# Optimization experiments

Hardware: AMD Instinct MI355X
Metric: run time of the kernel (lower is better)

## Reference

```python
"""One layer of a hybrid autoregressive decoder trunk with two parallel token mixers merged by learned per-channel sigmoid gates (Griffin/Hawk-style merge), modulated by a per-sequence conditioning vector (adaLN shift/scale/gate).

Inputs:  x (BATCH, SEQ, D_MODEL) float32 residual stream, c (BATCH, D_MODEL) float32 conditioning vector, plus per-layer parameters stacked on a leading DEPTH axis.
Output:  (BATCH, SEQ, D_MODEL) updated residual stream.

Layer math:
  shift, scale, gate = split(silu(c) @ W_ada + b_ada)
  h = RMSNorm(x) * (1 + scale) + shift
  [q | k | v | z_attn | u_conv | z_conv | g] = h @ W_in          (single combined input projection)
  branch A: causal dilated sliding-window attention, 3 head groups with (window, dilation)
            = (128,1), (512,4), (2048,16), QK-RMSNorm, NoPE; group outputs combined per head
            slot by their softmax denominators; times silu(z_attn); projected to D_MODEL.
  branch B: Conformer conv module: GLU -> causal depthwise conv (31) -> LayerNorm -> swish,
            times silu(z_conv); pointwise projection to D_MODEL.
  merged = sigmoid(g_A) * y_A + sigmoid(g_B) * y_B ;  x <- x + gate * (merged @ W_out)
"""
import jax, jax.numpy as jnp
from jax import lax
import numpy as np

D_MODEL = 1024
BATCH = 8
SEQ = 4096
DEPTH = 1

HEAD_DIM = 64
DILATED_GROUPS = ((128, 1), (512, 4), (2048, 16))
N_GROUPS = 3
HEADS_PER_GROUP = 8
ATTN_HEADS = N_GROUPS * HEADS_PER_GROUP
ATTN_QKV_WIDTH = ATTN_HEADS * HEAD_DIM
ATTN_WIDTH = HEADS_PER_GROUP * HEAD_DIM
CONV_WIDTH = D_MODEL // 2
CONV_KERNEL = 31
N_BRANCHES = 2
NORM_EPS = 1e-6
SPLITS = (ATTN_QKV_WIDTH, ATTN_QKV_WIDTH, ATTN_QKV_WIDTH, ATTN_WIDTH, 2 * CONV_WIDTH, CONV_WIDTH, N_BRANCHES * D_MODEL)
IN_WIDTH = 1536 * 3 + 512 + 1024 + 512 + 2048


def rms_norm(x, w):
    xf = x.astype(jnp.float32)
    y = xf * lax.rsqrt(jnp.mean(xf * xf, axis=-1, keepdims=True) + NORM_EPS)
    return (y * w.astype(jnp.float32)).astype(x.dtype)


def layer_norm(x, w, b):
    xf = x.astype(jnp.float32)
    mu = jnp.mean(xf, axis=-1, keepdims=True)
    var = jnp.mean(jnp.square(xf - mu), axis=-1, keepdims=True)
    y = (xf - mu) * lax.rsqrt(var + NORM_EPS)
    return (y * w.astype(jnp.float32) + b.astype(jnp.float32)).astype(x.dtype)


def dilated_window_attention(q, k, v, window, dilation):
    """Causal dilated sliding window: query t attends keys t, t-d, t-2d, ..., t-window.
    q, k, v: (B, S, H, Dh). Returns out (B, S, H, Dh) float32 and log-denominator lse (B, S, H).
    Keys are gathered by stride: positions with equal t mod d form a subsequence on which the
    pattern is a contiguous window of n = window // d past positions, evaluated with banded
    128-wide blocks (current block + previous block)."""
    B, S, H, Dh = q.shape
    d = dilation
    n = window // dilation
    L = S // d
    nb = -(-L // n)
    Lp = nb * n

    def to_sub(t):
        t = t.reshape(B, L, d, H, Dh).transpose(0, 2, 1, 3, 4).reshape(B * d, L, H, Dh)
        return jnp.pad(t, ((0, 0), (0, Lp - L), (0, 0), (0, 0)))

    qs, ks, vs = to_sub(q), to_sub(k), to_sub(v)
    BD = B * d
    qb = qs.reshape(BD, nb, n, H, Dh)

    def band(t):
        tp = jnp.pad(t, ((0, 0), (n, 0), (0, 0), (0, 0))).reshape(BD, nb + 1, n, H, Dh)
        return jnp.concatenate([tp[:, :-1], tp[:, 1:]], axis=2)

    kb, vb = band(ks), band(vs)
    s = jnp.einsum('bnqhd,bnkhd->bnhqk', qb, kb).astype(jnp.float32)
    blk = jnp.arange(nb)[:, None, None]
    qi = jnp.arange(n)[None, :, None]
    kj = jnp.arange(2 * n)[None, None, :]
    dist = qi + n - kj
    valid = (dist >= 0) & (dist <= n) & (blk * n - n + kj >= 0)
    s = jnp.where(valid[None, :, None], s, -jnp.inf)
    m = jnp.max(s, axis=-1, keepdims=True)
    p = jnp.exp(s - m)
    denom = jnp.sum(p, axis=-1, keepdims=True)
    o = jnp.einsum('bnhqk,bnkhd->bnqhd', p, vb.astype(jnp.float32))
    o = o / denom.transpose(0, 1, 3, 2, 4)
    lse = (m + jnp.log(denom))[..., 0].transpose(0, 1, 3, 2)

    def from_sub(t):
        rest = t.shape[3:]
        t = t.reshape((B, d, Lp) + rest)[:, :, :L]
        t = jnp.moveaxis(t, 1, 2)
        return t.reshape((B, S) + rest)

    return from_sub(o), from_sub(lse)


def depthwise_causal_conv(u, w, b):
    C = u.shape[-1]
    y = lax.conv_general_dilated(u, w.astype(u.dtype)[:, None, :], window_strides=(1,),
                                 padding=((CONV_KERNEL - 1, 0),),
                                 dimension_numbers=('NWC', 'WIO', 'NWC'),
                                 feature_group_count=C)
    return y + b.astype(u.dtype)


def hybrid_layer(x, c, w_ada, b_ada, norm_w, w_in, b_gate, q_norm_w, k_norm_w,
                 w_attn_proj, conv_w, conv_b, conv_ln_w, conv_ln_b, w_conv_proj, w_out):
    B, S, D = x.shape
    ada = jax.nn.silu(c) @ w_ada + b_ada
    shift, scale, gate = jnp.split(ada, 3, axis=-1)
    h = rms_norm(x, norm_w) * (1 + scale[:, None, :]) + shift[:, None, :]

    proj = h @ w_in
    offsets = tuple(int(o) for o in np.cumsum(SPLITS)[:-1])
    q, k, v, z_attn, u_conv, z_conv, g = jnp.split(proj, offsets, axis=-1)

    q = rms_norm(q.reshape(B, S, N_GROUPS, HEADS_PER_GROUP, HEAD_DIM), q_norm_w) * (HEAD_DIM ** -0.5)
    k = rms_norm(k.reshape(B, S, N_GROUPS, HEADS_PER_GROUP, HEAD_DIM), k_norm_w)
    v = v.reshape(B, S, N_GROUPS, HEADS_PER_GROUP, HEAD_DIM)
    outs, lses = [], []
    for gi, (window, dilation) in enumerate(DILATED_GROUPS):
        o, lse = dilated_window_attention(q[:, :, gi], k[:, :, gi], v[:, :, gi], window, dilation)
        outs.append(o)
        lses.append(lse)
    o_all = jnp.stack(outs, axis=0)
    wts = jax.nn.softmax(jnp.stack(lses, axis=0), axis=0)
    attn = jnp.sum(wts[..., None] * o_all, axis=0).reshape(B, S, ATTN_WIDTH).astype(x.dtype)
    y_attn = (attn * jax.nn.silu(z_attn)) @ w_attn_proj

    a_half, b_half = jnp.split(u_conv, 2, axis=-1)
    glu = a_half * jax.nn.sigmoid(b_half)
    cv = depthwise_causal_conv(glu, conv_w, conv_b)
    cv = jax.nn.silu(layer_norm(cv, conv_ln_w, conv_ln_b))
    y_conv = (cv * jax.nn.silu(z_conv)) @ w_conv_proj

    g_attn, g_conv = jnp.split(g + b_gate, 2, axis=-1)
    merged = jax.nn.sigmoid(g_attn) * y_attn + jax.nn.sigmoid(g_conv) * y_conv
    return x + gate[:, None, :] * (merged @ w_out)


def setup_inputs(seed: int = 0) -> dict:
    key = jax.random.key(seed)
    ks = jax.random.split(key, 18)
    f32 = jnp.float32

    def nrm(k, shape, scale):
        return jax.random.normal(k, shape, f32) * scale

    return {
        "x": nrm(ks[0], (BATCH, SEQ, D_MODEL), 1.0),
        "c": nrm(ks[1], (BATCH, D_MODEL), 1.0),
        "w_ada": nrm(ks[2], (DEPTH, D_MODEL, 3 * D_MODEL), D_MODEL ** -0.5),
        "b_ada": nrm(ks[3], (DEPTH, 3 * D_MODEL), 0.02),
        "norm_w": 1.0 + nrm(ks[4], (DEPTH, D_MODEL), 0.02),
        "w_in": nrm(ks[5], (DEPTH, D_MODEL, IN_WIDTH), D_MODEL ** -0.5),
        "b_gate": nrm(ks[6], (DEPTH, N_BRANCHES * D_MODEL), 0.02),
        "q_norm_w": 1.0 + nrm(ks[7], (DEPTH, HEAD_DIM), 0.02),
        "k_norm_w": 1.0 + nrm(ks[8], (DEPTH, HEAD_DIM), 0.02),
        "w_attn_proj": nrm(ks[9], (DEPTH, ATTN_WIDTH, D_MODEL), ATTN_WIDTH ** -0.5),
        "conv_w": nrm(ks[10], (DEPTH, CONV_KERNEL, CONV_WIDTH), CONV_KERNEL ** -0.5),
        "conv_b": nrm(ks[11], (DEPTH, CONV_WIDTH), 0.02),
        "conv_ln_w": 1.0 + nrm(ks[12], (DEPTH, CONV_WIDTH), 0.02),
        "conv_ln_b": nrm(ks[13], (DEPTH, CONV_WIDTH), 0.02),
        "w_conv_proj": nrm(ks[14], (DEPTH, CONV_WIDTH, D_MODEL), CONV_WIDTH ** -0.5),
        "w_out": nrm(ks[15], (DEPTH, D_MODEL, D_MODEL), D_MODEL ** -0.5),
    }


def reference(x, c, w_ada, b_ada, norm_w, w_in, b_gate, q_norm_w, k_norm_w,
              w_attn_proj, conv_w, conv_b, conv_ln_w, conv_ln_b, w_conv_proj, w_out):
    for l in range(DEPTH):
        x = hybrid_layer(x, c, w_ada[l], b_ada[l], norm_w[l], w_in[l], b_gate[l],
                         q_norm_w[l], k_norm_w[l], w_attn_proj[l], conv_w[l], conv_b[l],
                         conv_ln_w[l], conv_ln_b[l], w_conv_proj[l], w_out[l])
    return x
```

## Files before the change

### kernel.hip

```cpp
#include <hip/hip_runtime.h>
#include <cstdio>
#include <cstdint>

namespace pg8 {
#define PG8_LAS __attribute__((address_space(3)))
typedef unsigned short bf16_t;
typedef short bf16x8 __attribute__((ext_vector_type(8)));
typedef float f32x4 __attribute__((ext_vector_type(4)));
typedef unsigned u32x4 __attribute__((ext_vector_type(4)));
constexpr int BM = 256, BK = 64, HALF = 128, HTB = HALF * BK * 2, STAGE_BYTES = 8 * HTB, NXCD = 8, WGM = 8;

__host__ __device__ __forceinline__ int lds_byte(int r, int c) { const int st = (r >> 4) * 2 + (c >> 5), rr = r & 15, cc = c & 31, ob = rr * 64 + cc * 2; return st * 1024 + (ob ^ (((ob >> 9) & 1) << 5)); }
__host__ __device__ __forceinline__ void stage_rc(int b, int& R, int& C) { const int st = b / 1024, sb = b % 1024, swz = sb ^ (((sb >> 9) & 1) << 5); R = (st >> 1) * 16 + swz / 64; C = (st & 1) * 32 + (swz % 64) / 2; }
__host__ __device__ __forceinline__ int perm32(int rho) { const int n = rho >> 4, i = rho & 15; return 8 * (i >> 2) + 4 * n + (i & 3); }

struct Unit { int pm, pn; };
struct Gemm { const bf16_t* A; const bf16_t* Bt; int M, N, K; };

struct StaticOrder {
    int nM, nN, nwg, G, c;
    __host__ __device__ void init(int M, int N, int G_, int c_) { nM = M / BM; nN = N / BM; nwg = nM * nN; G = G_; c = c_; }
    __host__ __device__ bool next(int i, Unit& u) const {
        const long L = (long)i * G + c; if (L >= nwg) return false;
        int wgid = (int)L; { const int q = nwg / NXCD, r = nwg % NXCD, xcd = wgid % NXCD, off = wgid / NXCD; wgid = (xcd < r ? xcd * (q + 1) : r * (q + 1) + (xcd - r) * q) + off; }
// ... 52 lines not shown
                for (int m = 0; m < 4; ++m) { bf16_t* dst = base + (size_t)(rowb + ai * HALF + m * 16) * 512 + col0;
#pragma unroll
                    for (int bj = 0; bj < 2; ++bj) { f32x4 a = acc[ai][bj][m][0], b = acc[ai][bj][m][1];
#pragma unroll
                        for (int i = 0; i < 4; ++i) { a[i] = a[i] * sigmoidf_(a[i]); b[i] = b[i] * sigmoidf_(b[i]); }
                        __builtin_nontemporal_store(pack8(a, b), (u32x4*)(dst + bj * HALF)); } }
        } else if (pn < 24) {
            const int col0 = (pn - 20) * HALF + wc * 32 + 8 * fq;
#pragma unroll
            for (int ai = 0; ai < 2; ++ai)
#pragma unroll
                for (int m = 0; m < 4; ++m) { bf16_t* dst = GLU + (size_t)(rowb + ai * HALF + m * 16) * 512 + col0;
                    f32x4 a0 = acc[ai][0][m][0], a1 = acc[ai][0][m][1]; const f32x4 b0 = acc[ai][1][m][0], b1 = acc[ai][1][m][1];
#pragma unroll
                    for (int i = 0; i < 4; ++i) { a0[i] = a0[i] * sigmoidf_(b0[i]); a1[i] = a1[i] * sigmoidf_(b1[i]); }
                    __builtin_nontemporal_store(pack8(a0, a1), (u32x4*)(dst)); }
        } else {
            const int lc0 = (pn - 26) * BM + wc * 64 + 16 * fq;
            f32x4 bv[2][2];
#pragma unroll
            for (int bj = 0; bj < 2; ++bj)
#pragma unroll
                for (int n = 0; n < 2; ++n) bv[bj][n] = *(const f32x4*)(bgate + lc0 + 8 * bj + 4 * n);
#pragma unroll
            for (int ai = 0; ai < 2; ++ai)
#pragma unroll
                for (int m = 0; m < 4; ++m) { unsigned char* dst = (unsigned char*)SG + (size_t)(rowb + ai * HALF + m * 16) * 2048 + lc0;
                    u32x4 w;
#pragma unroll
                    for (int bj = 0; bj < 2; ++bj) { f32x4 a = acc[ai][bj][m][0] + bv[bj][0], b = acc[ai][bj][m][1] + bv[bj][1];
                        unsigned wa = 0u, wb = 0u;
#pragma unroll
                        for (int i = 0; i < 4; ++i) { wa = __builtin_amdgcn_cvt_pk_u8_f32(sigmoidf_(a[i]) * 255.0f, i, wa); wb = __builtin_amdgcn_cvt_pk_u8_f32(sigmoidf_(b[i]) * 255.0f, i, wb); }
                        if (bj == 0) { w.x = wa; w.y = wb; } else { w.z = wa; w.w = wb; } }
                    __builtin_nontemporal_store(w, (u32x4*)dst); }
        }
    }
};
struct EpiMerge2 {
    static constexpr bool PERM = true, AFTER_DRAIN = false; static constexpr int MIDK = 8;
    const unsigned char* SG; bf16_t* OUT;
    __device__ __forceinline__ void mid(f32x4 (&acc)[2][2][4][2], const Unit& u, int wr, int wc, int fr, int fq) const {
        asm volatile("" : "+v"(fr), "+v"(fq));
        const int rowb = u.pm * BM + wr * 64 + fr, col0 = u.pn * BM + wc * 32 + 8 * fq;
        typedef unsigned u32x2 __attribute__((ext_vector_type(2)));
#pragma unroll
        for (int ai = 0; ai < 2; ++ai)
#pragma unroll
            for (int m = 0; m < 4; ++m) { const size_t row = (size_t)(rowb + ai * HALF + m * 16);
#pragma unroll
                for (int bj = 0; bj < 2; ++bj) {
                    const u32x2 ga = *(const u32x2*)(SG + row * 2048 + col0 + bj * HALF), gc = *(const u32x2*)(SG + row * 2048 + 1024 + col0 + bj * HALF);
                    f32x4& a = acc[ai][bj][m][0]; f32x4& b = acc[ai][bj][m][1];
#pragma unroll
                    for (int i = 0; i < 4; ++i) {
                        a[i] *= (float)((ga.x >> (8 * i)) & 255u) * __builtin_amdgcn_rcpf(fmaxf((float)((gc.x >> (8 * i)) & 255u), 0.5f));
                        b[i] *= (float)((ga.y >> (8 * i)) & 255u) * __builtin_amdgcn_rcpf(fmaxf((float)((gc.y >> (8 * i)) & 255u), 0.5f)); } }
                if (m & 1) asm volatile("" ::: "memory"); }
    }
    __device__ __forceinline__ void operator()(const f32x4 (&acc)[2][2][4][2], const Unit& u, int wr, int wc, int fr, int fq) const {
        asm volatile("" : "+v"(fr), "+v"(fq));
        const int rowb = u.pm * BM + wr * 64 + fr, col0 = u.pn * BM + wc * 32 + 8 * fq;
        typedef unsigned u32x2 __attribute__((ext_vector_type(2)));
#pragma unroll
        for (int ai = 0; ai < 2; ++ai) {
            u32x2 gw[4][2];
#pragma unroll
            for (int m = 0; m < 4; ++m)
#pragma unroll
                for (int bj = 0; bj < 2; ++bj) gw[m][bj] = *(const u32x2*)(SG + (size_t)(rowb + ai * HALF + m * 16) * 2048 + 1024 + col0 + bj * HALF);
#pragma unroll
            for (int m = 0; m < 4; ++m) { const size_t row = (size_t)(rowb + ai * HALF + m * 16);
#pragma unroll
                for (int bj = 0; bj < 2; ++bj) { const u32x2 g2 = gw[m][bj];
                    f32x4 a = acc[ai][bj][m][0], b = acc[ai][bj][m][1];
#pragma unroll
                    for (int i = 0; i < 4; ++i) { a[i] *= fmaxf((float)((g2.x >> (8 * i)) & 255u), 0.5f) * (1.0f / 255.0f); b[i] *= fmaxf((float)((g2.y >> (8 * i)) & 255u), 0.5f) * (1.0f / 255.0f); }
                    *(u32x4*)(OUT + row * 1024 + col0 + bj * HALF) = pack8(a, b); } }
        }
    }
};
struct EpiOut {
    static constexpr bool PERM = true, AFTER_DRAIN = false; static constexpr int MIDK = 0;
    const float* X; float* OUT; const float* ADA;
    __device__ __forceinline__ void operator()(const f32x4 (&acc)[2][2][4][2], const Unit& u, int wr, int wc, int fr, int fq) const {
        asm volatile("" : "+v"(fr), "+v"(fq));
        const int rowb = u.pm * BM + wr * 64 + fr, col0 = u.pn * BM + wc * 32 + 8 * fq; const int b = (u.pm * BM) >> 12;
        f32x4 gv[2][2];
#pragma unroll
        for (int bj = 0; bj < 2; ++bj)
#pragma unroll
            for (int n = 0; n < 2; ++n) gv[bj][n] = *(const f32x4*)(ADA + (size_t)b * 3072 + 2048 + col0 + bj * HALF + 4 * n);
#pragma unroll
        for (int ai = 0; ai < 2; ++ai) {
            f32x4 xv[4][2][2];
#pragma unroll
            for (int m = 0; m < 4; ++m) { const size_t off = (size_t)(rowb + ai * HALF + m * 16) * 1024 + col0;
#pragma unroll
                for (int bj = 0; bj < 2; ++bj)
#pragma unroll
                    for (int n = 0; n < 2; ++n) xv[m][bj][n] = *(const f32x4*)(X + off + bj * HALF + 4 * n); }
#pragma unroll
            for (int m = 0; m < 4; ++m) { const size_t off = (size_t)(rowb + ai * HALF + m * 16) * 1024 + col0;
#pragma unroll
                for (int bj = 0; bj < 2; ++bj)
#pragma unroll
                    for (int n = 0; n < 2; ++n) *(f32x4*)(OUT + off + bj * HALF + 4 * n) = xv[m][bj][n] + gv[bj][n] * acc[ai][bj][m][n]; }
        }
    }
};

template <class Epi, class Sched, bool ALIGN_EPI = false, bool SP2 = false>
__device__ __forceinline__ void gemm_phase(PG8_LAS unsigned char* lds, const Gemm g, const Sched& S, const Epi& E) {
    const int tid = threadIdx.x, wid = __builtin_amdgcn_readfirstlane(tid >> 6), lane = tid & 63, wr = wid >> 2, wc = wid & 3, fr = lane & 15, fq = lane >> 4;
    const int K = g.K, nt = K / BK;
    unsigned voffA[2], voffB[2];
#pragma unroll
    for (int i = 0; i < 2; ++i) { int R, C; stage_rc(tid * 16 + i * 8192, R, C); const int Rb = Epi::PERM ? ((R & ~31) + perm32(R & 31)) : R;
        voffA[i] = (unsigned)(R * K + C) * 2u; voffB[i] = (unsigned)(Rb * K + C) * 2u; }
    const size_t kstep = (size_t)(BK * 2);
    const size_t hstep = (size_t)HALF * K * 2;
    const size_t tstep = 2 * hstep;
    const unsigned ldsw = (unsigned)wid * 1024u;
    const int aoff = lds_byte(wr * 64 + fr, fq * 8), boff = lds_byte(wc * 32 + fr, fq * 8);
#define PG8_SA(b, h) (((b) * 2 + (h)) * HTB)
#define PG8_SB(b, h) ((4 + (b) * 2 + (h)) * HTB)
#define PG8_STAGE(bufoff, gbase, voff) do { _Pragma("unroll") for (int _i = 0; _i < 2; ++_i) \
        __builtin_amdgcn_global_load_lds((const unsigned*)((const char*)(gbase) + (voff)[_i]), (PG8_LAS unsigned*)(lds + (bufoff) + ldsw + _i * 8192), 16, 0, 0); } while (0)
#define PG8_LDA(dst, b, h) do { _Pragma("unroll") for (int m = 0; m < 4; ++m) _Pragma("unroll") for (int k = 0; k < 2; ++k) dst[m][k] = *(const PG8_LAS bf16x8*)(lds + PG8_SA(b, h) + aoff + m * 2048 + k * 1024); } while (0)
#define PG8_LDB(dst, b, h) do { _Pragma("unroll") for (int n = 0; n < 2; ++n) _Pragma("unroll") for (int k = 0; k < 2; ++k) dst[n][k] = *(const PG8_LAS bf16x8*)(lds + PG8_SB(b, h) + boff + n * 2048 + k * 1024); } while (0)
#define PG8_MMA(ai, bj, At, Bt) do { __builtin_amdgcn_s_setprio(1); _Pragma("unroll") for (int m = 0; m < 4; ++m) _Pragma("unroll") for (int n = 0; n < 2; ++n) _Pragma("unroll") for (int k = 0; k < 2; ++k) \
        acc[ai][bj][m][n] = __builtin_amdgcn_mfma_f32_16x16x32_bf16(Bt[n][k], At[m][k], acc[ai][bj][m][n], 0, 0, 0); __builtin_amdgcn_s_setprio(0); } while (0)
#define PG8_WAIT_V(n) asm volatile("s_waitcnt vmcnt(" #n ")" ::: "memory")
#define PG8_WAIT_L(n) asm volatile("s_waitcnt lgkmcnt(" #n ")" ::: "memory")
#define PG8_BAR __builtin_amdgcn_s_barrier()
#define PG8_SCHED __builtin_amdgcn_sched_barrier(0)
    Unit cur, nxt; int ui = 0;
    if (!S.next(0, cur)) return;
    f32x4 acc[2][2][4][2];
#pragma unroll
    for (int a = 0; a < 2; ++a)
#pragma unroll
        for (int b = 0; b < 2; ++b)
#pragma unroll
            for (int m = 0; m < 4; ++m)
#pragma unroll
                for (int n = 0; n < 2; ++n) acc[a][b][m][n] = (f32x4){0.f, 0.f, 0.f, 0.f};
    bf16x8 At[4][2], B0[2][2], B1[2][2];
    const char* cA = (const char*)g.A + (size_t)cur.pm * tstep; const char* cB = (const char*)g.Bt + (size_t)cur.pn * tstep;
    S.a_ready(cur);
    if constexpr (SP2) {
        PG8_STAGE(PG8_SB(0, 0), cB, voffB); PG8_STAGE(PG8_SB(0, 1), cB + hstep, voffB); PG8_STAGE(PG8_SA(0, 0), cA, voffA); PG8_STAGE(PG8_SA(0, 1), cA + hstep, voffA);
        if (wr == 1) PG8_BAR;
        PG8_WAIT_V(2); PG8_BAR;
        PG8_STAGE(PG8_SB(1, 0), cB + kstep, voffB); PG8_STAGE(PG8_SA(1, 0), cA + kstep, voffA); PG8_STAGE(PG8_SB(1, 1), cB + hstep + kstep, voffB);
        PG8_WAIT_V(6); PG8_BAR;
    } else {
        PG8_STAGE(PG8_SB(0, 0), cB, voffB); PG8_STAGE(PG8_SA(0, 0), cA, voffA); PG8_STAGE(PG8_SB(0, 1), cB + hstep, voffB); PG8_STAGE(PG8_SA(0, 1), cA + hstep, voffA);
        if (wr == 1) PG8_BAR;
        PG8_WAIT_V(4); PG8_BAR;
        PG8_STAGE(PG8_SB(1, 0), cB + kstep, voffB); PG8_STAGE(PG8_SA(1, 0), cA + kstep, voffA); PG8_STAGE(PG8_SB(1, 1), cB + hstep + kstep, voffB);
        PG8_WAIT_V(6); PG8_BAR;
    }
    for (;;) {
        const bool has_next = S.next(ui + 1, nxt);
        const char* nA = has_next ? (const char*)g.A + (size_t)nxt.pm * tstep : cA; const char* nB = has_next ? (const char*)g.Bt + (size_t)nxt.pn * tstep : cB;
        for (int t = 0; t < nt; t += 2) {
            const bool last = (t == nt - 2);
            const char* a1 = cA + (size_t)(t + 1) * kstep;
            const char* a2 = last ? nA : cA + (size_t)(t + 2) * kstep; const char* b2 = last ? nB : cB + (size_t)(t + 2) * kstep;
            const char* a3 = a2 + kstep; const char* b3 = b2 + kstep;
            if (last && has_next) S.a_ready(nxt);
            if constexpr (Epi::MIDK > 0) { if (t == Epi::MIDK) E.mid(acc, cur, wr, wc, fr, fq); }
            if constexpr (SP2) {
            PG8_LDB(B0, 0, 0); PG8_LDB(B1, 0, 1); PG8_SCHED; PG8_LDA(At, 0, 0); PG8_STAGE(PG8_SA(1, 1), a1 + hstep, voffA);
            PG8_WAIT_V(8); PG8_WAIT_L(0); PG8_BAR; PG8_MMA(0, 0, At, B0); PG8_MMA(0, 1, At, B1); PG8_BAR; PG8_SCHED;
            PG8_LDA(At, 0, 1); PG8_STAGE(PG8_SB(0, 0), b2, voffB); PG8_STAGE(PG8_SB(0, 1), b2 + hstep, voffB); PG8_STAGE(PG8_SA(0, 0), a2, voffA);
            PG8_WAIT_V(8); PG8_WAIT_L(0); PG8_BAR; PG8_MMA(1, 0, At, B0); PG8_MMA(1, 1, At, B1); PG8_BAR; PG8_SCHED;
            PG8_LDB(B0, 1, 0); PG8_LDB(B1, 1, 1); PG8_SCHED; PG8_LDA(At, 1, 0); PG8_STAGE(PG8_SA(0, 1), a2 + hstep, voffA);
            PG8_WAIT_V(8); PG8_WAIT_L(0); PG8_BAR; PG8_MMA(0, 0, At, B0); PG8_MMA(0, 1, At, B1); PG8_BAR; PG8_SCHED;
            PG8_LDA(At, 1, 1); PG8_STAGE(PG8_SB(1, 0), b3, voffB); PG8_STAGE(PG8_SB(1, 1), b3 + hstep, voffB); PG8_STAGE(PG8_SA(1, 0), a3, voffA);
            PG8_WAIT_V(8); PG8_WAIT_L(0); PG8_BAR; PG8_MMA(1, 0, At, B0); PG8_MMA(1, 1, At, B1); PG8_BAR; PG8_SCHED;
            } else {
            PG8_LDB(B0, 0, 0); PG8_SCHED; PG8_LDA(At, 0, 0); PG8_STAGE(PG8_SA(1, 1), a1 + hstep, voffA);
            PG8_WAIT_L(8); PG8_BAR; PG8_WAIT_L(0); PG8_MMA(0, 0, At, B0); PG8_BAR; PG8_SCHED;
            PG8_LDB(B1, 0, 1); PG8_STAGE(PG8_SB(0, 0), b2, voffB);
            PG8_BAR; PG8_WAIT_L(0); PG8_MMA(0, 1, At, B1); PG8_BAR;
            PG8_LDA(At, 0, 1); PG8_STAGE(PG8_SA(0, 0), a2, voffA);
            PG8_BAR; PG8_WAIT_L(0); PG8_MMA(1, 0, At, B0); PG8_BAR; PG8_SCHED;
            PG8_STAGE(PG8_SB(0, 1), b2 + hstep, voffB);
// ... 89 lines not shown
__device__ __forceinline__ unsigned xb_add(unsigned* p, unsigned v) { return __hip_atomic_fetch_add(p, v, __ATOMIC_RELAXED, __HIP_MEMORY_SCOPE_AGENT); }
__device__ __forceinline__ unsigned xb_xcc_id() { return (unsigned)__builtin_amdgcn_s_getreg((3 << 11) | 20) & 0xFu; }
#define XB_SPIN(cond, bar) do { unsigned _sp = 0; while (cond) { __builtin_amdgcn_s_sleep(1); \
    if ((++_sp & 255u) == 0u) { if (xb_ld(&(bar)[XB_TMO])) break; if (_sp > XB_SPIN_CAP) { atomicAdd(&(bar)[XB_TMO], 1u); break; } } } } while (0)
struct XcdBarrier { unsigned* bar; unsigned x; volatile LAS unsigned* st; };
__device__ __forceinline__ XcdBarrier xcd_barrier_post(unsigned* bar, volatile LAS unsigned* st) {
    XcdBarrier b; b.bar = bar; b.x = xb_xcc_id(); b.st = st;
    if (threadIdx.x == 0) (void)xb_add(&bar[XB_XCNT(b.x)], 1u);
    return b;
}
__device__ __forceinline__ void xcd_barrier_complete(unsigned* bar, unsigned x, unsigned& nloc, unsigned& nx) {
    const unsigned G = gridDim.x * gridDim.y * gridDim.z;
    unsigned sum, cnt, mine, sp = 0u;
    for (;;) {
        sum = 0u; cnt = 0u; mine = 0u;
#pragma unroll
        for (unsigned j = 0; j < 16; ++j) { const unsigned c = xb_ld(&bar[XB_XCNT(j)]); sum += c; cnt += (c > 0u) ? 1u : 0u; mine = (j == x) ? c : mine; }
        if (sum == G) break;
        __builtin_amdgcn_s_sleep(1);
        if ((++sp & 255u) == 0u) { if (xb_ld(&bar[XB_TMO])) break; if (sp > XB_SPIN_CAP) { atomicAdd(&bar[XB_TMO], 1u); break; } }
    }
    nloc = mine > 0u ? mine : 1u; nx = cnt > 0u ? cnt : 1u;
}
__device__ __forceinline__ void xcd_barrier(const XcdBarrier& b) {
    asm volatile("s_waitcnt vmcnt(0)" ::: "memory");
    __syncthreads();
    if (threadIdx.x == 0) {
        unsigned* bar = b.bar;
        __builtin_amdgcn_s_waitcnt(0);
        unsigned nloc = b.st[0], nx = b.st[1];
        if (nloc == 0u) { xcd_barrier_complete(bar, b.x, nloc, nx); b.st[0] = nloc; b.st[1] = nx; }
        const unsigned old = xb_add(&bar[XB_XSUB(b.x)], 1u);
        const unsigned gen = old / nloc;
        if (old + 1u == (gen + 1u) * nloc) {
            __builtin_amdgcn_fence(__ATOMIC_RELEASE, "agent");
            asm volatile("s_waitcnt vmcnt(0)" ::: "memory");
            const unsigned og = xb_add(&bar[XB_TOP], 1u);
            const unsigned tg = og / nx;
            if (og + 1u == (tg + 1u) * nx) xb_add(&bar[XB_TOPGEN], 1u);
            else XB_SPIN(xb_ld(&bar[XB_TOPGEN]) == tg, bar);
            __builtin_amdgcn_fence(__ATOMIC_ACQUIRE, "agent");
            xb_add(&bar[XB_XGEN(b.x)], 1u);
            asm volatile("s_waitcnt vmcnt(0)" ::: "memory");
        } else {
            XB_SPIN(xb_ld(&bar[XB_XGEN(b.x)]) == gen, bar);
            __builtin_amdgcn_fence(__ATOMIC_ACQUIRE, "agent");
            asm volatile("s_waitcnt vmcnt(0)" ::: "memory");
        }
    }
    __syncthreads();
}

__device__ __forceinline__ float wave_sum(float v) {
#pragma unroll
    for (int o = 1; o < 64; o <<= 1) v += __shfl_xor(v, o);
    return v;
}
__device__ __forceinline__ unsigned f2bf(float f) { unsigned u = __builtin_bit_cast(unsigned, f); return (u + 0x7fffu + ((u >> 16) & 1u)) >> 16; }
__device__ __forceinline__ unsigned pk2(float lo, float hi) { return f2bf(lo) | (f2bf(hi) << 16); }

__device__ __forceinline__ int win_phys(int n0) {
    if (n0 < 4608) { const int reg = n0 / 1536, c = n0 - reg * 1536, head = c >> 6, dh = (c >> 5) & 1; return (reg * 6 + (head >> 2)) * 256 + 128 * dh + 32 * (head & 3); }
    if (n0 >= 5120 && n0 < 6144) { const int c = n0 - 5120, half = c >> 9, cc = c & 511; return (20 + (cc >> 7)) * 256 + 128 * half + (cc & 127); }
    return n0;
}
__device__ __forceinline__ int win_phys_g(int n) { const int c = n - 6656, cl = c & 255; return 6656 + (c & ~255) + 128 * ((cl >> 3) & 1) + 32 * (cl >> 6) + 8 * ((cl >> 4) & 3) + (cl & 7); }
template <bool WIN>
__device__ __forceinline__ void p0_transpose_item(const float* W, int K, int N, bf16* WT, LAS float* scr, int item, int lane, int ldt = 0) {
    if (ldt == 0) ldt = K;
    const int nblk = N / 32, kb = item / nblk, nb = item % nblk, k0 = 64 * kb, n0 = 32 * nb;
    const int prow = WIN ? win_phys(n0) : n0;
#pragma unroll 8
    for (int i = 0; i < 32; ++i) { const int kk = 2 * i + (lane >> 5); scr[kk * 33 + (lane & 31)] = __builtin_nontemporal_load(W + (size_t)(k0 + kk) * N + n0 + (lane & 31)); }
    LDS_WAIT(); asm volatile("" ::: "memory");
    const int c = lane & 7;
#pragma unroll
    for (int j = 0; j < 4; ++j) { const int n = (lane >> 3) + 8 * j; const LAS float* s = scr + (8 * c) * 33 + n;
        v4u o; o.x = pk2(s[0 * 33], s[1 * 33]); o.y = pk2(s[2 * 33], s[3 * 33]); o.z = pk2(s[4 * 33], s[5 * 33]); o.w = pk2(s[6 * 33], s[7 * 33]);
        const int rown = (WIN && n0 >= 6656) ? win_phys_g(n0 + n) : prow + n;
        *(GAS v4u*)(WT + (size_t)rown * ldt + k0 + 8 * c) = o; }
    LDS_WAIT(); asm volatile("" ::: "memory");
}

template <bool WIN>
__device__ __forceinline__ void p0_transpose_item64(const float* W, int K, int N, bf16* WT, LAS float* scr, int item, int lane, int ldt = 0) {
    if (ldt == 0) ldt = K;
    const int nblk = N / 64, kb = item / nblk, nb = item % nblk, k0 = 64 * kb, n0 = 64 * nb;
#pragma unroll 4
    for (int i = 0; i < 16; ++i) { const int kk = 4 * i + (lane >> 4), c4 = 4 * (lane & 15);
        const f32x4 v = __builtin_nontemporal_load((const f32x4*)(W + (size_t)(k0 + kk) * N + n0 + c4));
        LAS float* d = scr + kk * 65 + c4; d[0] = v.x; d[1] = v.y; d[2] = v.z; d[3] = v.w; }
    LDS_WAIT(); asm volatile("" ::: "memory");
    const int c = lane & 7;
#pragma unroll
    for (int j = 0; j < 8; ++j) { const int n = (lane >> 3) + 8 * j; const LAS float* s = scr + (8 * c) * 65 + n;
        v4u o; o.x = pk2(s[0 * 65], s[1 * 65]); o.y = pk2(s[2 * 65], s[3 * 65]); o.z = pk2(s[4 * 65], s[5 * 65]); o.w = pk2(s[6 * 65], s[7 * 65]);
        const int nn = n0 + n; const int rown = !WIN ? nn : (nn >= 6656 ? win_phys_g(nn) : win_phys(nn & ~31) + (nn & 31));
        *(GAS v4u*)(WT + (size_t)rown * ldt + k0 + 8 * c) = o; }
    LDS_WAIT(); asm volatile("" ::: "memory");
}

struct Args { const float* in[16]; float* out; unsigned char* ws; int ph_lo, ph_hi; };
__device__ __forceinline__ int crow(int r, int hi) { return (r & 3) + 8 * (r >> 2) + 4 * hi; }
__device__ __forceinline__ s16x4 vtr(const LAS char* p) { typedef short v4i16_t __attribute__((ext_vector_type(4))); return __builtin_bit_cast(s16x4, __builtin_amdgcn_ds_read_tr16_b64_v4i16((LAS v4i16_t*)p)); }

__device__ __forceinline__ void glds16s(const void* sbase, unsigned voff, unsigned lds_dst) { unsigned keep;
    const unsigned long long sb = (unsigned long long)sbase;
    const unsigned lo = (unsigned)__builtin_amdgcn_readfirstlane((int)(unsigned)sb), hi = (unsigned)__builtin_amdgcn_readfirstlane((int)(unsigned)(sb >> 32));
    const unsigned long long sbu = ((unsigned long long)hi << 32) | lo;
    asm volatile("s_mov_b32 %0, m0\n\ts_mov_b32 m0, %3\n\ts_nop 4\n\tglobal_load_lds_dwordx4 %1, %2\n\ts_mov_b32 m0, %0" : "=&s"(keep) : "v"(voff), "s"(sbu), "s"(lds_dst) : "memory"); }
struct KTile { bf16x8 k[4]; };
struct VTile { v4u v[4]; };
__device__ __forceinline__ void load_k(KTile& T, const bf16* Kp, int row0, int r32, int hi) {
    const bf16* kr = Kp + (size_t)(row0 + r32) * HD + 8 * hi;
#pragma unroll
    for (int ks = 0; ks < 4; ++ks) T.k[ks] = *(const GAS bf16x8*)(kr + 16 * ks);
}
__device__ __forceinline__ void load_v(VTile& T, const bf16* Vp, int row0, int lane) {
#pragma unroll
    for (int i = 0; i < 4; ++i) { const int c = lane + 64 * i; T.v[i] = *(const GAS v4u*)(Vp + (size_t)(row0 + (c >> 3)) * HD + (c & 7) * 8); }
}
template <int TAU>
__device__ __forceinline__ void att_tile(const KTile& TK, const VTile& TV, const bf16x8 (&qf)[4], float& m, float& l, f32x16 (&o)[2], LAS char* vl, const LAS char* vrd, int lane, int r32, int hi) {
    f32x16 s = {};
#pragma unroll
    for (int ks = 0; ks < 4; ++ks) s = __builtin_amdgcn_mfma_f32_32x32x16_bf16(TK.k[ks], qf[ks], s, 0, 0, 0);
#pragma unroll
    for (int i = 0; i < 4; ++i) { const int c = lane + 64 * i, key = c >> 3, ch = c & 7; *(LAS v4u*)(vl + (ch >> 2) * 2048 + key * 64 + (ch & 3) * 16) = TV.v[i]; }
    if (TAU == 0) {
#pragma unroll
        for (int r = 0; r < 16; ++r) if (crow(r, hi) < r32) s[r] = -INFINITY;
    }
    if (TAU == 4) {
#pragma unroll
        for (int r = 0; r < 16; ++r) if (crow(r, hi) > r32) s[r] = -INFINITY;
    }
    float tm = fmaxf(fmaxf(s[0], s[1]), s[2]);
#pragma unroll
    for (int r = 3; r < 15; r += 2) tm = fmaxf(fmaxf(tm, s[r]), s[r + 1]);
    tm = fmaxf(tm, s[15]);
    tm = fmaxf(tm, __shfl_xor(tm, 32));
    if (__any(tm > m)) {
        const float mn = fmaxf(m, tm), al = __builtin_amdgcn_exp2f(m - mn);
        l *= al; o[0] = o[0] * al; o[1] = o[1] * al; m = mn;
    }
    float ps = 0.f;
#pragma unroll
    for (int r = 0; r < 16; ++r) { s[r] = __builtin_amdgcn_exp2f(s[r] - m); ps += s[r]; }
    l += ps;
    v4u pw0, pw1;
    pw0.x = cvt_pk_bf16(s[0], s[1]); pw0.y = cvt_pk_bf16(s[2], s[3]); pw0.z = cvt_pk_bf16(s[4], s[5]); pw0.w = cvt_pk_bf16(s[6], s[7]);
    pw1.x = cvt_pk_bf16(s[8], s[9]); pw1.y = cvt_pk_bf16(s[10], s[11]); pw1.z = cvt_pk_bf16(s[12], s[13]); pw1.w = cvt_pk_bf16(s[14], s[15]);
    const bf16x8 pf0 = __builtin_bit_cast(bf16x8, pw0), pf1 = __builtin_bit_cast(bf16x8, pw1);
    LDS_WAIT(); asm volatile("" ::: "memory");
#pragma unroll
    for (int d0 = 0; d0 < 2; ++d0) {
        const s16x4 a0 = vtr(vrd + d0 * 2048), a1 = vtr(vrd + d0 * 2048 + 512), a2 = vtr(vrd + d0 * 2048 + 1024), a3 = vtr(vrd + d0 * 2048 + 1536);
        const bf16x8 vf0 = (bf16x8){a0[0], a0[1], a0[2], a0[3], a1[0], a1[1], a1[2], a1[3]};
        const bf16x8 vf1 = (bf16x8){a2[0], a2[1], a2[2], a2[3], a3[0], a3[1], a3[2], a3[3]};
        o[d0] = __builtin_amdgcn_mfma_f32_32x32x16_bf16(vf0, pf0, o[d0], 0, 0, 0);
        o[d0] = __builtin_amdgcn_mfma_f32_32x32x16_bf16(vf1, pf1, o[d0], 0, 0, 0);
    }
    asm volatile("" ::: "memory");
}

__global__ void __launch_bounds__(NWAVES * 64, 2) mega_fwd(Args args) {
    extern __shared__ __attribute__((aligned(16))) unsigned char lds_raw[];
    LAS unsigned char* lds = (LAS unsigned char*)lds_raw;
    const int tid = threadIdx.x, lane = tid & 63, wave = __builtin_amdgcn_readfirstlane(tid >> 6);
    const int G = gridDim.x; const int bx = blockIdx.x; const int vcu = (G % 8 == 0) ? (bx % 8) * (G / 8) + bx / 8 : bx;
    unsigned char* ws = args.ws;
    const float* x = args.in[0]; const float* cvec = args.in[1]; const float* w_ada = args.in[2]; const float* b_ada = args.in[3]; const float* norm_w = args.in[4];
    const float* w_in = args.in[5]; const float* b_gate = args.in[6]; const float* q_norm_w = args.in[7]; const float* k_norm_w = args.in[8]; const float* w_attn_proj = args.in[9];
    const float* conv_w = args.in[10]; const float* conv_b = args.in[11]; const float* conv_ln_w = args.in[12]; const float* conv_ln_b = args.in[13];
    const float* w_conv_proj = args.in[14]; const float* w_out = args.in[15];
    float* out = args.out;
    float* ADA = (float*)(ws + WS_ADA);
    bf16* WIN = (bf16*)(ws + WS_WIN); bf16* W2 = (bf16*)(ws + WS_WA); bf16* WO = (bf16*)(ws + WS_WO);
    float* LSE = (float*)(ws + WS_LSE);
    bf16* HB = (bf16*)(ws + WS_H); bf16* A2 = (bf16*)(ws + WS_A2A);
    bf16* QB = (bf16*)(ws + WS_Q); bf16* KB = (bf16*)(ws + WS_K); bf16* VB = (bf16*)(ws + WS_V);
    bf16* MG = (bf16*)(ws + WS_MG);
    bf16* ZA = (bf16*)(ws + WS_ZA); bf16* GLU = (bf16*)(ws + WS_GLU); bf16* ZC = (bf16*)(ws + WS_ZC);
    bf16* SG = (bf16*)out;

    if (tid < 32) ((LAS unsigned*)(lds + MISC_OFF))[tid] = 0u;
    __syncthreads();
    XcdBarrier bar = xcd_barrier_post((unsigned*)(ws + WS_CTL) + 4096, (volatile LAS unsigned*)(lds + MISC_OFF) + 8);
#define GRID_BAR(k) xcd_barrier(bar)
    const int lo = args.ph_lo, hi_ph = args.ph_hi;
#define IN(k) (lo <= (k) && (k) < hi_ph)
#define BOTH(k) (IN(k) && IN((k) + 1))
    const int gw = vcu * NWAVES + wave, NGW = G * NWAVES;

    if (IN(0)) {
        {
            LAS float* sc = (LAS float*)lds; LAS float* part = (LAS float*)(lds + 32768);
            if (bx < ADA_N / 64) {
                for (int i = tid; i < BATCH * DM; i += NWAVES * 64) { const float v = cvec[i]; sc[i] = v * sigmoidf_(v); }
                __syncthreads();
                for (int item = bx; item < ADA_N / 64; item += G) {
                    const int j = item * 64 + lane; float a[BATCH];
#pragma unroll
                    for (int b = 0; b < BATCH; ++b) a[b] = 0.f;
#pragma unroll 4
                    for (int kk = 0; kk < 128; ++kk) { const int k = wave * 128 + kk; const float w = __builtin_nontemporal_load(w_ada + (size_t)k * ADA_N + j);
#pragma unroll
                        for (int b = 0; b < BATCH; ++b) a[b] += sc[b * DM + k] * w; }
#pragma unroll
                    for (int b = 0; b < BATCH; ++b) part[(wave * BATCH + b) * 64 + lane] = a[b];
                    __syncthreads();
                    { float s = b_ada[j];
#pragma unroll
                      for (int w = 0; w < NWAVES; ++w) s += part[(w * BATCH + wave) * 64 + lane];
                      ADA[(size_t)wave * ADA_N + j] = s; }
                    __syncthreads();
                }
            }
        }
        if (bx >= ADA_N / 64 || G <= ADA_N / 64) {
            LAS float* scr = (LAS float*)(lds + RING_OFF + wave * 16640);
            constexpr int I_IN = (DM / 64) * (NIN / 64), I_A = (CW / 64) * (DM / 64), I_O = (DM / 64) * (DM / 64);
            constexpr int NITEMS = I_IN + 2 * I_A + I_O;
            const int nsk = G > ADA_N / 64 ? ADA_N / 64 : 0;
            for (int it = (bx - nsk) * NWAVES + wave; it < NITEMS; it += (G - nsk) * NWAVES) {
                int r = it;
                if (r < I_IN) { p0_transpose_item64<true>(w_in, DM, NIN, WIN, scr, r, lane); continue; } r -= I_IN;
                if (r < I_A) { p0_transpose_item64<false>(w_attn_proj, CW, DM, W2, scr, r, lane, DM); continue; } r -= I_A;
                if (r < I_A) { p0_transpose_item64<false>(w_conv_proj, CW, DM, W2 + CW, scr, r, lane, DM); continue; } r -= I_A;
                p0_transpose_item64<false>(w_out, DM, DM, WO, scr, r, lane);
            }
        }
        if (BOTH(0)) GRID_BAR(0);
    }

    if (IN(1)) {
        for (int rb = gw; rb < M / 16; rb += NGW) {
            const int row0 = rb * 16, b = row0 >> 12;
            f32x4 gm[4], ga[4];
#pragma unroll
            for (int j = 0; j < 4; ++j) { const int c = 4 * lane + 256 * j;
                const f32x4 nw = *(const f32x4*)(norm_w + c), sc = *(const f32x4*)(ADA + (size_t)b * ADA_N + DM + c);
                gm[j] = nw * (sc + 1.0f); ga[j] = *(const f32x4*)(ADA + (size_t)b * ADA_N + c); }
            for (int r = 0; r < 16; ++r) {
                const GAS f32x4* xr = (const GAS f32x4*)(x + (size_t)(row0 + r) * DM) + lane;
                f32x4 v[4]; float s2 = 0.f;
#pragma unroll
                for (int j = 0; j < 4; ++j) { v[j] = __builtin_nontemporal_load(xr + 64 * j); s2 += (v[j].x * v[j].x + v[j].y * v[j].y) + (v[j].z * v[j].z + v[j].w * v[j].w); }
                const float rstd = __builtin_amdgcn_rsqf(wave_sum(s2) * (1.f / DM) + pg8::NORM_EPS);
                GAS v2u* o8 = (GAS v2u*)(HB + (size_t)(row0 + r) * DM) + lane;
#pragma unroll
                for (int j = 0; j < 4; ++j) { const f32x4 y = v[j] * rstd * gm[j] + ga[j]; v2u w; w.x = cvt_pk_bf16(y.x, y.y); w.y = cvt_pk_bf16(y.z, y.w); o8[64 * j] = w; }
            }
        }
        if (BOTH(1)) GRID_BAR(1);
    }

    if (IN(2)) {
        pg8::Gemm g{HB, WIN, M, NIN, DM}; pg8::StaticOrder S; S.init(M, NIN, G, bx);
        pg8::EpiIn E{QB, (WS_K - WS_Q) / 2, ZA, (WS_ZC - WS_ZA) / 2, GLU, SG, q_norm_w, k_norm_w, b_gate};
        pg8::gemm_phase<pg8::EpiIn, pg8::StaticOrder, true, true>(lds + RING_OFF, g, S, E);
        if (BOTH(2)) GRID_BAR(2);
    }

    if (IN(3)) {
        {
            LAS unsigned* in32 = (LAS unsigned*)lds;
            LAS float* ot = (LAS float*)(lds + 65536);
            const int cp = tid & 255, th = tid >> 8;
            float w0[CK], w1[CK];
#pragma unroll
            for (int j = 0; j < CK; ++j) { const f32x2 w = *(const f32x2*)(conv_w + j * CW + 2 * cp); w0[j] = w.x; w1[j] = w.y; }
            const f32x2 cb = *(const f32x2*)(conv_b + 2 * cp);
            v4u pf[8];
#define CONV_FETCH(TILE) { const int b_ = (TILE) >> 7, t0_ = ((TILE) & 127) * 32; \
                _Pragma("unroll") for (int i = 0; i < 8; ++i) { int c = tid + 512 * i; c = c < 62 * 64 ? c : 62 * 64 - 1; const int r = c >> 6, ch = c & 63, t = t0_ - 30 + r; \
                    v4u val = *(const GAS v4u*)(GLU + ((size_t)b_ * SEQ + (t < 0 ? 0 : t)) * CW + ch * 8); if (t < 0) val = (v4u){0u, 0u, 0u, 0u}; pf[i] = val; } }
            if (bx < M / 32) CONV_FETCH(bx)
            for (int tile = bx; tile < M / 32; tile += G) {
                const int b = tile >> 7, t0 = (tile & 127) * 32; const size_t row0 = (size_t)b * SEQ + t0;
#pragma unroll
                for (int i = 0; i < 8; ++i) { const int c = tid + 512 * i; if (c < 62 * 64) *(LAS v4u*)(lds + (size_t)c * 16) = pf[i]; }
                v4u zc[4];
#pragma unroll
                for (int q = 0; q < 4; ++q) zc[q] = *(const GAS v4u*)(ZC + (row0 + wave + 8 * q) * CW + lane * 8);
                __syncthreads();
                { const int nt_ = tile + G < M / 32 ? tile + G : tile; CONV_FETCH(nt_) }
                unsigned xs[46];
#pragma unroll
                for (int i = 0; i < 46; ++i) xs[i] = in32[(th * 16 + i) * 256 + cp];
#pragma unroll
                for (int tl = 0; tl < 16; ++tl) { float a0 = cb.x, a1 = cb.y;
#pragma unroll
                    for (int j = 0; j < CK; ++j) { const unsigned xv = xs[tl + j]; a0 += w0[j] * bf_lo(xv); a1 += w1[j] * bf_hi(xv); }
                    *(LAS f32x2*)(ot + (th * 16 + tl) * CW + 2 * cp) = (f32x2){a0, a1}; }
                __syncthreads();
                {
                    const f32x4 lw0 = *(const f32x4*)(conv_ln_w + lane * 8), lw1 = *(const f32x4*)(conv_ln_w + lane * 8 + 4);
                    const f32x4 lb0 = *(const f32x4*)(conv_ln_b + lane * 8), lb1 = *(const f32x4*)(conv_ln_b + lane * 8 + 4);
#pragma unroll
                    for (int q = 0; q < 4; ++q) { const int tl = wave + 8 * q;
                        f32x4 v0 = *(const LAS f32x4*)(ot + tl * CW + lane * 8), v1 = *(const LAS f32x4*)(ot + tl * CW + lane * 8 + 4);
                        const float mean = wave_sum((v0.x + v0.y) + (v0.z + v0.w) + (v1.x + v1.y) + (v1.z + v1.w)) * (1.f / CW);
                        v0 = v0 - mean; v1 = v1 - mean;
                        const float var = wave_sum((v0.x * v0.x + v0.y * v0.y) + (v0.z * v0.z + v0.w * v0.w) + (v1.x * v1.x + v1.y * v1.y) + (v1.z * v1.z + v1.w * v1.w)) * (1.f / CW);
                        const float rstd = __builtin_amdgcn_rsqf(var + pg8::NORM_EPS);
                        v0 = v0 * rstd * lw0 + lb0; v1 = v1 * rstd * lw1 + lb1;
                        const v4u zq = zc[q];
                        const float z[8] = {bf_lo(zq.x), bf_hi(zq.x), bf_lo(zq.y), bf_hi(zq.y), bf_lo(zq.z), bf_hi(zq.z), bf_lo(zq.w), bf_hi(zq.w)};
#pragma unroll
                        for (int i = 0; i < 4; ++i) { v0[i] = v0[i] * sigmoidf_(v0[i]) * z[i]; v1[i] = v1[i] * sigmoidf_(v1[i]) * z[4 + i]; }
                        *(GAS v4u*)(A2 + (row0 + tl) * DM + CW + lane * 8) = pg8::pack8(v0, v1); }
                }
// ... 64 lines not shown
                    } else { \
                        const size_t mrow = (size_t)(MROW0) + tq; \
                        v2u zz[8]; \
                        _Pragma("unroll") for (int d0 = 0; d0 < 2; ++d0) _Pragma("unroll") for (int rg = 0; rg < 4; ++rg) zz[d0 * 4 + rg] = *(const GAS v2u*)(ZA + mrow * CW + h * 64 + 32 * d0 + 8 * rg + 4 * hi); \
                        _Pragma("unroll") for (int d0 = 0; d0 < 2; ++d0) _Pragma("unroll") for (int rg = 0; rg < 4; ++rg) { const v2u pw = pp[d0 * 4 + rg]; const v2u zw = zz[d0 * 4 + rg]; \
                            const float e0 = (o[d0][4 * rg] * sc_own + sc_p * bf_lo(pw.x)) * bf_lo(zw.x), e1 = (o[d0][4 * rg + 1] * sc_own + sc_p * bf_hi(pw.x)) * bf_hi(zw.x); \
                            const float e2 = (o[d0][4 * rg + 2] * sc_own + sc_p * bf_lo(pw.y)) * bf_lo(zw.y), e3 = (o[d0][4 * rg + 3] * sc_own + sc_p * bf_hi(pw.y)) * bf_hi(zw.y); \
                            v2u w; w.x = cvt_pk_bf16(e0, e1); w.y = cvt_pk_bf16(e2, e3); \
                            *(GAS v2u*)(A2 + mrow * DM + h * 64 + 32 * d0 + 8 * rg + 4 * hi) = w; } } \
                } while (0)
#define ATT_LOAD_Q(DST, QP, ROW) do { _Pragma("unroll") for (int ks = 0; ks < 4; ++ks) DST[ks] = *(const GAS bf16x8*)((QP) + (size_t)(ROW) * HD + 16 * ks + 8 * hi); } while (0)
#define ATT_LOAD_P(PBO, PBL, TQ) do { _Pragma("unroll") for (int d0 = 0; d0 < 2; ++d0) _Pragma("unroll") for (int rg = 0; rg < 4; ++rg) pp[d0 * 4 + rg] = *(const GAS v2u*)((PBO) + (size_t)(TQ) * HD + 32 * d0 + 8 * rg + 4 * hi); \
                plse = (PBL)[TQ]; } while (0)
            bf16x8 qf[4], qn[4]; v2u pp[8]; float plse;
            {
                const int NCH = BATCH * HPG * 16;
                if (vcu < NCH) { const int bh = vcu >> 4, res = vcu & 15; const size_t base = (size_t)(((bh >> 3) * 3 + 2) * 8 + (bh & 7)) * SEQ * HD;
                    ATT_LOAD_Q(qf, QB + base, res * 256 + 32 * wave + r32);
                    asm volatile("s_waitcnt vmcnt(0)" ::: "memory"); ATT_BAR();
                    ATT_DMA(false, KB + base, res * 256, 0, 8, ATT_K0, false); }
                int kpar = 0;
                for (int ch = vcu; ch < NCH; ch += G, kpar ^= 1) {
                    const int bh = ch >> 4, res = ch & 15, b = bh >> 3, h = bh & 7; const size_t base = (size_t)((b * 3 + 2) * 8 + h) * SEQ * HD;
                    const int chn = ch + G < NCH ? ch + G : ch, bhn = chn >> 4, resn = chn & 15; const size_t basen = (size_t)(((bhn >> 3) * 3 + 2) * 8 + (bhn & 7)) * SEQ * HD;
                    const int kbuf = kpar ? ATT_K1 : ATT_K0, knext = kpar ? ATT_K0 : ATT_K1;
                    if (ch == vcu) asm volatile("s_waitcnt vmcnt(0)" ::: "memory");
                    asm volatile("" : "+v"(qf[0]), "+v"(qf[1]), "+v"(qf[2]), "+v"(qf[3]));
                    ATT_BAR();
                    ATT_DMA(true, VB + base, res * 256, 0, 8, ATT_V, false);
                    if (ch + G < NCH) { ATT_DMA(false, KB + basen, resn * 256, 0, 8, knext, true);
                        ATT_ROUND(2, res * 256, 32 * wave, 32 * wave - 128, wave - 4, kbuf, 4, res, PB + (size_t)bh * SEQ * HD, PL + (size_t)bh * SEQ, 0, 4, QB + basen, resn * 256 + 32 * wave + r32); }
                    else { ATT_ROUND(2, res * 256, 32 * wave, 32 * wave - 128, wave - 4, kbuf, 4, res, PB + (size_t)bh * SEQ * HD, PL + (size_t)bh * SEQ, 0, 0, QB + basen, resn * 256 + 32 * wave + r32); }
#pragma unroll
                    for (int ks = 0; ks < 4; ++ks) qf[ks] = qn[ks];
                }
                asm volatile("s_waitcnt vmcnt(0)" ::: "memory"); ATT_BAR();
            }
            GRID_BAR(6);
            for (int item = vcu; item < BATCH * HPG * 4; item += G) {
                const int span = item & 3, h = (item >> 2) & 7, b = item >> 5, bh = b * 8 + h;
                bf16* pbo = PB + (size_t)bh * SEQ * HD; float* pbl = PL + (size_t)bh * SEQ;
                const size_t base1 = (size_t)((b * 3 + 1) * 8 + h) * SEQ * HD, base0 = (size_t)((b * 3 + 0) * 8 + h) * SEQ * HD;
#define ITEM_RND(RD, G_, BASE_, RROW_, QB0_, TSH_, TOK0_) const int G_ = (RD) < 4 ? 1 : 0; const size_t BASE_ = (RD) < 4 ? base1 : base0; \
                const int RROW_ = (RD) < 4 ? (RD) * 1024 : 0, QB0_ = (RD) < 4 ? (span << 8) : (span << 10) + (((RD) - 4) << 8), TSH_ = (RD) < 4 ? 2 : 0, TOK0_ = (RD) < 4 ? (RD) : 0;
                { ITEM_RND(0, g_, base_, rrow_, qb0_, tsh_, tok0_)
                  ATT_LOAD_Q(qf, QB + base_, rrow_ + qb0_ + 32 * wave + r32);
                  asm volatile("s_waitcnt vmcnt(0)" ::: "memory"); ATT_BAR();
                  ATT_DMA(false, KB + base_, rrow_, qb0_ - 128, 12, ATT_K0, false); }
                for (int rd = 0; rd < 8; ++rd) {
                    ITEM_RND(rd, g, base, rrow, qb0, tsh, tok0)
                    const int rdn = rd + 1 < 8 ? rd + 1 : rd; ITEM_RND(rdn, gn, basen, rrown, qb0n, tshn, tok0n)
                    const int kbuf = (rd & 1) ? ATT_K1 : ATT_K0, knext = (rd & 1) ? ATT_K0 : ATT_K1;
                    if (rd == 0 || rd == 4) asm volatile("s_waitcnt vmcnt(0)" ::: "memory");
                    asm volatile("" : "+v"(qf[0]), "+v"(qf[1]), "+v"(qf[2]), "+v"(qf[3]));
                    ATT_BAR();
                    ATT_DMA(true, VB + base, rrow, qb0 - 128, 12, ATT_V, false);
                    if (rd + 1 < 8) { ATT_DMA(false, KB + basen, rrown, qb0n - 128, 12, knext, true);
                        ATT_ROUND(g, rrow, qb0 + 32 * wave, qb0 + 32 * wave - 128, wave, kbuf, tsh, tok0, pbo, pbl, (size_t)b * SEQ, 6, QB + basen, rrown + qb0n + 32 * wave + r32); }
                    else { ATT_ROUND(g, rrow, qb0 + 32 * wave, qb0 + 32 * wave - 128, wave, kbuf, tsh, tok0, pbo, pbl, (size_t)b * SEQ, 0, QB + basen, rrown + qb0n + 32 * wave + r32); }
#pragma unroll
                    for (int ks = 0; ks < 4; ++ks) qf[ks] = qn[ks];
                }
#undef ITEM_RND
            }
            asm volatile("s_waitcnt vmcnt(0)" ::: "memory"); ATT_BAR();
#undef ATT_BAR
#undef ATT_DMA
#undef ATT_ROUND
#undef ATT_LOAD_Q
#undef ATT_LOAD_P
        }
        if (BOTH(3)) GRID_BAR(3);
    }

    if (IN(4)) {
        { pg8::Gemm g{A2, W2, M, DM, DM}; pg8::StaticOrder S; S.init(M, DM, G, bx);
          pg8::EpiMerge2 E{(const unsigned char*)SG, MG};
          pg8::gemm_phase<pg8::EpiMerge2, pg8::StaticOrder, true, true>(lds + RING_OFF, g, S, E); }
        if (BOTH(4)) GRID_BAR(4);
    }

    if (IN(5)) {
        pg8::Gemm g{MG, WO, M, DM, DM}; pg8::StaticOrder S; S.init(M, DM, G, bx);
        pg8::EpiOut E{x, out, ADA};
        pg8::gemm_phase<pg8::EpiOut, pg8::StaticOrder, true, true>(lds + RING_OFF, g, S, E);
    }
#undef IN
#undef BOTH
}

extern "C" void kernel_launch(void* const* d_in, const int* in_sizes, int n_in, void* d_out, int out_size, void* d_ws, size_t ws_size, hipStream_t stream) {
    static int grid = 0;
    if (grid == 0) {
        if (n_in != 16 || in_sizes[0] != M * DM || out_size != M * DM || ws_size < WS_END) { fprintf(stderr, "kernel_launch: unexpected shapes (n_in %d, in0 %d, out %d, ws %zu)\n", n_in, n_in > 0 ? in_sizes[0] : -1, out_size, ws_size); grid = -1; return; }
        int dev = 0, cus = 0, per_cu = 0;
        if (hipGetDevice(&dev) != hipSuccess || hipDeviceGetAttribute(&cus, hipDeviceAttributeMultiprocessorCount, dev) != hipSuccess) { grid = -1; return; }
        if (hipFuncSetAttribute((const void*)mega_fwd, hipFuncAttributeMaxDynamicSharedMemorySize, LDS_BYTES) != hipSuccess) { fprintf(stderr, "kernel_launch: hipFuncSetAttribute failed\n"); grid = -1; return; }
        if (hipOccupancyMaxActiveBlocksPerMultiprocessor(&per_cu, (const void*)mega_fwd, NWAVES * 64, LDS_BYTES) != hipSuccess || per_cu < 1) { fprintf(stderr, "kernel_launch: occupancy query says %d\n", per_cu); (void)hipGetLastError(); per_cu = 1; }
        if (per_cu > 1) per_cu = 1;
        grid = cus * per_cu;
    }
    if (grid < 0) return;
    (void)hipMemsetAsync((char*)d_ws + WS_CTL, 0, CTL_ZERO_BYTES, stream);
    Args a{};
    for (int i = 0; i < 16; ++i) a.in[i] = (const float*)d_in[i];
    a.out = (float*)d_out; a.ws = (unsigned char*)d_ws;
    a.ph_lo = 0; a.ph_hi = N_PHASES;
    hipLaunchKernelGGL(mega_fwd, dim3(grid), dim3(NWAVES * 64), LDS_BYTES, stream, a);
}
```

Measured before the change: 886.6 us.

## Transpose output-GEMM epilogue through LDS for coalesced stores; revert weight transpose tile

The final residual-update epilogue now stages each accumulator fragment through a per-wave swizzled LDS scratch, so every lane reads and writes whole 16-byte row segments of x and out instead of scattered fragment-layout chunks. This aims to coalesce the fp32 residual loads and stores of the largest output tensor. Separately, the phase-0 weight transpose goes back from 64x64 tiles to the 32-column variant, which changes per-wave scratch size and item counts. The LDS round-trip adds extra LDS traffic and relies on scratch placed past the ring buffer fitting in the LDS allocation.

```diff
diff --git a/kernel.hip b/kernel.hip
--- a/kernel.hip
+++ b/kernel.hip
@@ -158,15 +158,16 @@
 };
 struct EpiOut {
     static constexpr bool PERM = true, AFTER_DRAIN = false; static constexpr int MIDK = 0;
-    const float* X; float* OUT; const float* ADA;
+    const float* X; float* OUT; const float* ADA; PG8_LAS unsigned char* scr;
     __device__ __forceinline__ void operator()(const f32x4 (&acc)[2][2][4][2], const Unit& u, int wr, int wc, int fr, int fq) const {
         asm volatile("" : "+v"(fr), "+v"(fq));
-        const int rowb = u.pm * BM + wr * 64 + fr, col0 = u.pn * BM + wc * 32 + 8 * fq; const int b = (u.pm * BM) >> 12;
-        f32x4 gv[2][2];
-#pragma unroll
-        for (int bj = 0; bj < 2; ++bj)
-#pragma unroll
-            for (int n = 0; n < 2; ++n) gv[bj][n] = *(const f32x4*)(ADA + (size_t)b * 3072 + 2048 + col0 + bj * HALF + 4 * n);
+        const int r8 = 2 * fq + (fr >> 3), c8 = fr & 7;
+        const int rowb = u.pm * BM + wr * 64 + r8, col0 = u.pn * BM + wc * 32 + 4 * c8; const int b = (u.pm * BM) >> 12;
+        PG8_LAS unsigned char* w0 = scr + fr * 128 + 16 * ((2 * fq) ^ (fr & 7)); PG8_LAS unsigned char* w1 = scr + fr * 128 + 16 * ((2 * fq + 1) ^ (fr & 7));
+        const PG8_LAS unsigned char* r0 = scr + r8 * 128 + 16 * (c8 ^ (r8 & 7)); const PG8_LAS unsigned char* r1 = r0 + 8 * 128;
+        f32x4 gv[2];
+#pragma unroll
+        for (int bj = 0; bj < 2; ++bj) gv[bj] = *(const f32x4*)(ADA + (size_t)b * 3072 + 2048 + col0 + bj * HALF);
 #pragma unroll
         for (int ai = 0; ai < 2; ++ai) {
             f32x4 xv[4][2][2];
@@ -175,13 +176,15 @@
 #pragma unroll
                 for (int bj = 0; bj < 2; ++bj)
 #pragma unroll
-                    for (int n = 0; n < 2; ++n) xv[m][bj][n] = *(const f32x4*)(X + off + bj * HALF + 4 * n); }
+                    for (int h = 0; h < 2; ++h) xv[m][bj][h] = *(const f32x4*)(X + off + (size_t)h * 8 * 1024 + bj * HALF); }
 #pragma unroll
             for (int m = 0; m < 4; ++m) { const size_t off = (size_t)(rowb + ai * HALF + m * 16) * 1024 + col0;
 #pragma unroll
-                for (int bj = 0; bj < 2; ++bj)
-#pragma unroll
-                    for (int n = 0; n < 2; ++n) *(f32x4*)(OUT + off + bj * HALF + 4 * n) = xv[m][bj][n] + gv[bj][n] * acc[ai][bj][m][n]; }
+                for (int bj = 0; bj < 2; ++bj) {
+                    *(PG8_LAS f32x4*)w0 = acc[ai][bj][m][0]; *(PG8_LAS f32x4*)w1 = acc[ai][bj][m][1];
+                    const f32x4 t0 = *(const PG8_LAS f32x4*)r0, t1 = *(const PG8_LAS f32x4*)r1;
+                    *(f32x4*)(OUT + off + bj * HALF) = xv[m][bj][0] + gv[bj] * t0;
+                    *(f32x4*)(OUT + off + (size_t)8 * 1024 + bj * HALF) = xv[m][bj][1] + gv[bj] * t1; } }
         }
     }
 };
@@ -437,24 +440,6 @@
     LDS_WAIT(); asm volatile("" ::: "memory");
 }
 
-template <bool WIN>
-__device__ __forceinline__ void p0_transpose_item64(const float* W, int K, int N, bf16* WT, LAS float* scr, int item, int lane, int ldt = 0) {
-    if (ldt == 0) ldt = K;
-    const int nblk = N / 64, kb = item / nblk, nb = item % nblk, k0 = 64 * kb, n0 = 64 * nb;
-#pragma unroll 4
-    for (int i = 0; i < 16; ++i) { const int kk = 4 * i + (lane >> 4), c4 = 4 * (lane & 15);
-        const f32x4 v = __builtin_nontemporal_load((const f32x4*)(W + (size_t)(k0 + kk) * N + n0 + c4));
-        LAS float* d = scr + kk * 65 + c4; d[0] = v.x; d[1] = v.y; d[2] = v.z; d[3] = v.w; }
-    LDS_WAIT(); asm volatile("" ::: "memory");
-    const int c = lane & 7;
-#pragma unroll
-    for (int j = 0; j < 8; ++j) { const int n = (lane >> 3) + 8 * j; const LAS float* s = scr + (8 * c) * 65 + n;
-        v4u o; o.x = pk2(s[0 * 65], s[1 * 65]); o.y = pk2(s[2 * 65], s[3 * 65]); o.z = pk2(s[4 * 65], s[5 * 65]); o.w = pk2(s[6 * 65], s[7 * 65]);
-        const int nn = n0 + n; const int rown = !WIN ? nn : (nn >= 6656 ? win_phys_g(nn) : win_phys(nn & ~31) + (nn & 31));
-        *(GAS v4u*)(WT + (size_t)rown * ldt + k0 + 8 * c) = o; }
-    LDS_WAIT(); asm volatile("" ::: "memory");
-}
-
 struct Args { const float* in[16]; float* out; unsigned char* ws; int ph_lo, ph_hi; };
 __device__ __forceinline__ int crow(int r, int hi) { return (r & 3) + 8 * (r >> 2) + 4 * hi; }
 __device__ __forceinline__ s16x4 vtr(const LAS char* p) { typedef short v4i16_t __attribute__((ext_vector_type(4))); return __builtin_bit_cast(s16x4, __builtin_amdgcn_ds_read_tr16_b64_v4i16((LAS v4i16_t*)p)); }
@@ -574,16 +559,16 @@
             }
         }
         if (bx >= ADA_N / 64 || G <= ADA_N / 64) {
-            LAS float* scr = (LAS float*)(lds + RING_OFF + wave * 16640);
-            constexpr int I_IN = (DM / 64) * (NIN / 64), I_A = (CW / 64) * (DM / 64), I_O = (DM / 64) * (DM / 64);
+            LAS float* scr = (LAS float*)(lds + RING_OFF + wave * 16384);
+            constexpr int I_IN = (DM / 64) * (NIN / 32), I_A = (CW / 64) * (DM / 32), I_O = (DM / 64) * (DM / 32);
             constexpr int NITEMS = I_IN + 2 * I_A + I_O;
             const int nsk = G > ADA_N / 64 ? ADA_N / 64 : 0;
             for (int it = (bx - nsk) * NWAVES + wave; it < NITEMS; it += (G - nsk) * NWAVES) {
                 int r = it;
-                if (r < I_IN) { p0_transpose_item64<true>(w_in, DM, NIN, WIN, scr, r, lane); continue; } r -= I_IN;
-                if (r < I_A) { p0_transpose_item64<false>(w_attn_proj, CW, DM, W2, scr, r, lane, DM); continue; } r -= I_A;
-                if (r < I_A) { p0_transpose_item64<false>(w_conv_proj, CW, DM, W2 + CW, scr, r, lane, DM); continue; } r -= I_A;
-                p0_transpose_item64<false>(w_out, DM, DM, WO, scr, r, lane);
+                if (r < I_IN) { p0_transpose_item<true>(w_in, DM, NIN, WIN, scr, r, lane); continue; } r -= I_IN;
+                if (r < I_A) { p0_transpose_item<false>(w_attn_proj, CW, DM, W2, scr, r, lane, DM); continue; } r -= I_A;
+                if (r < I_A) { p0_transpose_item<false>(w_conv_proj, CW, DM, W2 + CW, scr, r, lane, DM); continue; } r -= I_A;
+                p0_transpose_item<false>(w_out, DM, DM, WO, scr, r, lane);
             }
         }
         if (BOTH(0)) GRID_BAR(0);
@@ -814,7 +799,7 @@
 
     if (IN(5)) {
         pg8::Gemm g{MG, WO, M, DM, DM}; pg8::StaticOrder S; S.init(M, DM, G, bx);
-        pg8::EpiOut E{x, out, ADA};
+        pg8::EpiOut E{x, out, ADA, lds + RING_OFF + RING_BYTES + wave * 2048};
         pg8::gemm_phase<pg8::EpiOut, pg8::StaticOrder, true, true>(lds + RING_OFF, g, S, E);
     }
 #undef IN
```

Result: no change. 875.8 us (-1.2%).
